# Performance work log

Measured on AMD Instinct MI355X. Metric: run time of the kernel, lower is better.

## Reference

```python
import math
import jax
import jax.numpy as jnp
from jax import lax

D_MODEL = 1024
BATCH = 8
SEQ = 4096
DEPTH = 4

GRID_W = 64
CTX_LEN = 256
N_MIXERS = 2
HEAD_DIM = 64
RWKV_HEADS = D_MODEL // HEAD_DIM
DECAY_LORA = 64
AAA_LORA = 64
MV_LORA = 32
GATE_LORA = 160
N_MIX_COEF = 6
DIFF_HEADS = D_MODEL // (2 * HEAD_DIM)
D_FF = 4 * D_MODEL
Q_BLOCK = 128
ROPE_THETA = 10000.0
ROPE_PAIRS = HEAD_DIM // 4
NORM_EPS = 1e-6
SUBLN_EPS = 1e-5
GN_EPS = 64e-5
N_RWKV = (DEPTH + 1) // 2
N_DIFF = DEPTH // 2
N_VRES = N_RWKV - 1


def _rmsnorm(x, g, eps=NORM_EPS):
    xf = x.astype(jnp.float32)
    y = xf * lax.rsqrt(jnp.mean(jnp.square(xf), axis=-1, keepdims=True) + eps)
    return (y * g).astype(x.dtype)


def _modulate(h, shift, scale):
    return h * (1 + scale) + shift


def _sqrelu_mlp(h, w1, w2):
    return jnp.square(jax.nn.relu(h @ w1)) @ w2


def _rope_tables(L):
    rows = L // GRID_W
    row = jnp.repeat(jnp.arange(rows, dtype=jnp.int32), GRID_W)
    col = jnp.tile(jnp.arange(GRID_W, dtype=jnp.int32), rows)
    inv = ROPE_THETA ** (-jnp.arange(ROPE_PAIRS, dtype=jnp.float32) / ROPE_PAIRS)
    ang_r = row.astype(jnp.float32)[:, None] * inv[None, :]
    ang_c = col.astype(jnp.float32)[:, None] * inv[None, :]
    return (jnp.cos(ang_r), jnp.sin(ang_r), jnp.cos(ang_c), jnp.sin(ang_c))


def _rope_half(x, cos, sin):
    x1, x2 = jnp.split(x, 2, axis=-1)
    return jnp.concatenate([x1 * cos - x2 * sin, x1 * sin + x2 * cos], axis=-1)


def _rope2d(x, rope):
    cos_r, sin_r, cos_c, sin_c = rope
    xr, xc = jnp.split(x, 2, axis=-1)
    return jnp.concatenate([_rope_half(xr, cos_r, sin_r), _rope_half(xc, cos_c, sin_c)], axis=-1).astype(x.dtype)


def _token_shift(h):
    z = jnp.zeros_like(h[:, :1])
    prev = jnp.concatenate([z, h[:, :-1]], axis=1)
    nxt = jnp.concatenate([h[:, 1:], z], axis=1)
    return 0.5 * (prev + nxt) - h


def _rwkv_features(h, mix, w_rkv, w0, w1, w2, a0, a1, a2, g1, g2, k_k, k_a, vres):
    B, T, _ = h.shape
    xx = _token_shift(h)
    xr, xw, xk, xv, xa, xg = (h + xx * mix[m] for m in range(N_MIX_COEF))
    r, k, v = jnp.einsum('sbtd,sde->sbte', jnp.stack([xr, xk, xv]), w_rkv)
    decays = tuple(
        jnp.exp(-jnp.exp(-jax.nn.softplus(-(w0[d] + jnp.tanh(xw @ w1[d]) @ w2[d]).astype(jnp.float32)) - 0.5))
        for d in range(2))
    gates = tuple(jax.nn.sigmoid(xg @ g1[d]) @ g2[d] for d in range(2))
    a = jax.nn.sigmoid(a0 + (xa @ a1) @ a2)
    if vres is not None:
        v_first, v0, v1, v2 = vres
        v = v + (v_first - v) * jax.nn.sigmoid(v0 + (xv @ v1) @ v2)
    kk = (k * k_k).reshape(B, T, RWKV_HEADS, HEAD_DIM)
    inv_norm = lax.rsqrt(jnp.maximum(jnp.sum(jnp.square(kk.astype(jnp.float32)), -1, keepdims=True), 1e-24))
    kk = (kk * inv_norm.astype(kk.dtype)).reshape(B, T, D_MODEL)
    k = k * (1 + (a - 1) * k_a)
    return (r, k, v, kk, a, decays, gates)


def _wkv_scan(r, decay, k, v, a_vec, b_vec, s0, reverse):
    B, T, _ = r.shape

    def to_steps(t):
        return jnp.moveaxis(t.astype(jnp.float32).reshape(B, T, RWKV_HEADS, HEAD_DIM), 1, 0)

    def step(S, inp):
        r_t, w_t, k_t, v_t, a_t, b_t = inp
        sa = jnp.einsum('bhvk,bhk->bhv', S, a_t)
        S = S * w_t[:, :, None, :] + sa[..., None] * b_t[:, :, None, :] + v_t[..., None] * k_t[:, :, None, :]
        return S, jnp.einsum('bhvk,bhk->bhv', S, r_t)

    s_fin, o = lax.scan(step, s0, tuple(to_steps(t) for t in (r, decay, k, v, a_vec, b_vec)), reverse=reverse)
    return s_fin, jnp.moveaxis(o, 0, 1).reshape(B, T, D_MODEL)


def _group_norm(o, g, b):
    B, T, _ = o.shape
    oh = o.astype(jnp.float32).reshape(B, T, RWKV_HEADS, HEAD_DIM)
    mu = jnp.mean(oh, axis=-1, keepdims=True)
    var = jnp.mean(jnp.square(oh - mu), axis=-1, keepdims=True)
    on = ((oh - mu) * lax.rsqrt(var + GN_EPS)).reshape(B, T, D_MODEL)
    return on * g + b


def _rwkv_output(f, o_f, o_b, r_k, ln_g, ln_b, w_o):
    r, k, v, _, _, _, gates = f
    B, T, _ = r.shape
    hs = (B, T, RWKV_HEADS, HEAD_DIM)
    bonus = (jnp.sum((r * k).reshape(hs) * r_k, axis=-1, keepdims=True) * v.reshape(hs)).reshape(B, T, D_MODEL)
    y_f = (_group_norm(o_f, ln_g, ln_b).astype(r.dtype) + bonus) * gates[0]
    y_b = (_group_norm(o_b, ln_g, ln_b).astype(r.dtype) + bonus) * gates[1]
    return (y_f + y_b) @ w_o


def _scan_dir(f, d, s_init, reverse):
    r, k, v, kk, a, decays, _ = f
    return _wkv_scan(r, decays[d], k, v, -kk, kk * a, s_init, reverse)


def _rwkv_mixer(h_lat, h_ctx, feat_params, out_params, vres_lat, vres_ctx, need_ctx_out):
    f_ctx = _rwkv_features(h_ctx, *feat_params, vres_ctx)
    f_lat = _rwkv_features(h_lat, *feat_params, vres_lat)
    s0 = jnp.zeros((h_lat.shape[0], RWKV_HEADS, HEAD_DIM, HEAD_DIM), jnp.float32)
    s_cf, o_cf = _scan_dir(f_ctx, 0, s0, False)
    _, o_lf = _scan_dir(f_lat, 0, s_cf, False)
    s_cb, o_cb = _scan_dir(f_ctx, 1, s0, True)
    _, o_lb = _scan_dir(f_lat, 1, s_cb, True)
    y_lat = _rwkv_output(f_lat, o_lf.astype(h_lat.dtype), o_lb.astype(h_lat.dtype), *out_params)
    y_ctx = _rwkv_output(f_ctx, o_cf.astype(h_ctx.dtype), o_cb.astype(h_ctx.dtype), *out_params) if need_ctx_out else None
    return y_lat, y_ctx, f_lat[2], f_ctx[2]


def _diff_attention(h_lat, h_ctx, w_qkv, w_o, lq1, lk1, lq2, lk2, subln_g, lambda_init, rope, need_ctx_out):
    B, L, _ = h_lat.shape

    def project(h):
        T = h.shape[1]
        q, k, v = jnp.split(h @ w_qkv, 3, axis=-1)
        q = q.reshape(B, T, DIFF_HEADS, 2, HEAD_DIM).transpose(0, 2, 3, 1, 4)
        k = k.reshape(B, T, DIFF_HEADS, 2, HEAD_DIM).transpose(0, 2, 3, 1, 4)
        v = v.reshape(B, T, DIFF_HEADS, 2 * HEAD_DIM).transpose(0, 2, 1, 3)
        return q, k, v

    q_l, k_l, v_l = project(h_lat)
    _, k_c, v_c = project(h_ctx) if not need_ctx_out else (None, None, None)
    if need_ctx_out:
        q_c, k_c, v_c = project(h_ctx)
    q_l = _rope2d(q_l, rope)
    k_l = _rope2d(k_l, rope)
    lam = (jnp.exp(jnp.sum(lq1 * lk1).astype(jnp.float32)) - jnp.exp(jnp.sum(lq2 * lk2).astype(jnp.float32))
           + lambda_init)
    scale = HEAD_DIM ** -0.5

    def combine(s):
        p = jax.nn.softmax(s.astype(jnp.float32) * scale, axis=-1)
        return p[:, :, 0] - lam * p[:, :, 1]

    def head_out(o):
        T = o.shape[1]
        o = _rmsnorm(o, subln_g, SUBLN_EPS) * (1 - lambda_init)
        return o.reshape(B, T, D_MODEL) @ w_o

    k_all = jnp.concatenate([k_l, k_c], axis=3)
    v_all = jnp.concatenate([v_l, v_c], axis=2)
    nb = L // Q_BLOCK
    q_blocks = q_l.reshape(B, DIFF_HEADS, 2, nb, Q_BLOCK, HEAD_DIM).transpose(3, 0, 1, 2, 4, 5)

    def block(qb):
        a = combine(jnp.einsum('bhsqd,bhskd->bhsqk', qb, k_all))
        return jnp.einsum('bhqk,bhkv->bhqv', a.astype(v_all.dtype), v_all)

    o_l = lax.map(block, q_blocks)
    o_l = o_l.transpose(1, 0, 3, 2, 4).reshape(B, L, DIFF_HEADS, 2 * HEAD_DIM)
    y_lat = head_out(o_l)
    y_ctx = None
    if need_ctx_out:
        a_c = combine(jnp.einsum('bhsqd,bhskd->bhsqk', q_c, k_c))
        o_c = jnp.einsum('bhqk,bhkv->bhqv', a_c.astype(v_c.dtype), v_c).transpose(0, 2, 1, 3)
        y_ctx = head_out(o_c)
    return y_lat, y_ctx


def setup_inputs(seed: int = 0) -> dict:
    key = jax.random.key(seed)
    ks = iter(jax.random.split(key, 48))
    D = D_MODEL

    def nrm(shape, s):
        return jax.random.normal(next(ks), shape, jnp.float32) * s

    def uni(shape, lo, hi):
        return jax.random.uniform(next(ks), shape, jnp.float32, lo, hi)

    return {
        'x': nrm((BATCH, SEQ, D), 1.0),
        'c': nrm((BATCH, D), 1.0),
        'ctx': nrm((BATCH, CTX_LEN, D), 1.0),
        'c_ctx': nrm((D,), 1.0),
        'ada_w': nrm((DEPTH, D, 6 * D), 0.5 * D ** -0.5),
        'ada_b': nrm((DEPTH, 6 * D), 0.01),
        'norm_g': 1.0 + nrm((DEPTH, 2, D), 0.02),
        'final_g': 1.0 + nrm((D,), 0.02),
        'rw_mix': uni((N_RWKV, N_MIX_COEF, D), 0.0, 1.0),
        'rw_w_rkv': nrm((N_RWKV, 3, D, D), D ** -0.5),
        'rw_w0': uni((N_RWKV, 2, D), -6.0, -1.0),
        'rw_w1': nrm((N_RWKV, 2, D, DECAY_LORA), D ** -0.5),
        'rw_w2': nrm((N_RWKV, 2, DECAY_LORA, D), 0.1 * DECAY_LORA ** -0.5),
        'rw_a0': nrm((N_RWKV, D), 0.1),
        'rw_a1': nrm((N_RWKV, D, AAA_LORA), D ** -0.5),
        'rw_a2': nrm((N_RWKV, AAA_LORA, D), 0.1 * AAA_LORA ** -0.5),
        'rw_g1': nrm((N_RWKV, 2, D, GATE_LORA), D ** -0.5),
        'rw_g2': nrm((N_RWKV, 2, GATE_LORA, D), GATE_LORA ** -0.5),
        'rw_kk': 0.85 + nrm((N_RWKV, D), 0.02),
        'rw_ka': 1.0 + nrm((N_RWKV, D), 0.02),
        'rw_rk': nrm((N_RWKV, RWKV_HEADS, HEAD_DIM), 0.1),
        'rw_ln_g': 1.0 + nrm((N_RWKV, D), 0.02),
        'rw_ln_b': nrm((N_RWKV, D), 0.01),
        'rw_w_o': nrm((N_RWKV, D, D), D ** -0.5),
        'rw_v0': 1.0 + nrm((N_VRES, D), 0.02),
        'rw_v1': nrm((N_VRES, D, MV_LORA), D ** -0.5),
        'rw_v2': nrm((N_VRES, MV_LORA, D), 0.1 * MV_LORA ** -0.5),
        'da_w_qkv': nrm((N_DIFF, D, 3 * D), D ** -0.5),
        'da_w_o': nrm((N_DIFF, D, D), D ** -0.5),
        'da_lq1': nrm((N_DIFF, HEAD_DIM), 0.1),
        'da_lk1': nrm((N_DIFF, HEAD_DIM), 0.1),
        'da_lq2': nrm((N_DIFF, HEAD_DIM), 0.1),
        'da_lk2': nrm((N_DIFF, HEAD_DIM), 0.1),
        'da_subln_g': 1.0 + nrm((N_DIFF, 2 * HEAD_DIM), 0.02),
        'mlp_w1': nrm((DEPTH, D, D_FF), D ** -0.5),
        'mlp_w2': nrm((DEPTH, D_FF, D), D_FF ** -0.5),
    }


def reference(x, c, ctx, c_ctx, ada_w, ada_b, norm_g, final_g,
              rw_mix, rw_w_rkv, rw_w0, rw_w1, rw_w2, rw_a0, rw_a1, rw_a2,
              rw_g1, rw_g2, rw_kk, rw_ka, rw_rk, rw_ln_g, rw_ln_b, rw_w_o,
              rw_v0, rw_v1, rw_v2,
              da_w_qkv, da_w_o, da_lq1, da_lk1, da_lq2, da_lk2, da_subln_g,
              mlp_w1, mlp_w2):
    L = x.shape[1]
    rope = _rope_tables(L)
    xc = ctx
    v_first_lat = None
    v_first_ctx = None
    for i in range(DEPTH):
        last = i == DEPTH - 1
        mod_lat = (jax.nn.silu(c) @ ada_w[i] + ada_b[i])[:, None, :]
        mod_ctx = jax.nn.silu(c_ctx) @ ada_w[i] + ada_b[i]
# ... rest of the reference not shown
```

## Files before the change

### kernel.hip

```cpp
#include <hip/hip_runtime.h>
#include <hip/hip_cooperative_groups.h>
#include <cstdio>
namespace cg = cooperative_groups;

#define DI __device__ __forceinline__
typedef unsigned short bf16_t;
using bf16x8 = __attribute__((ext_vector_type(8))) short;
using f32x16 = __attribute__((ext_vector_type(16))) float;
typedef __bf16 bfv2 __attribute__((ext_vector_type(2)));
typedef float fv2 __attribute__((ext_vector_type(2)));
#define MFMA32(a, b, c) __builtin_amdgcn_mfma_f32_32x32x16_bf16((a), (b), (c), 0, 0, 0)

constexpr int D = 1024, NB = 8, SL = 4096, CL = 256;
constexpr int NLAT = NB * SL, NCTX = NB * CL, NTOK = NLAT + NCTX;
constexpr int HROWS = NTOK / 2;
constexpr int TK = SL + CL;
constexpr size_t MiB = 1048576;
constexpr size_t OFF_W = 0, OFF_XC = 36 * MiB, OFF_MODS = 44 * MiB, OFF_MISC = 45 * MiB, OFF_VF = 46 * MiB, OFF_TR = 114 * MiB;
constexpr size_t W_RKV = 0;
constexpr size_t W_L1 = W_RKV + 3072ull * 2048;
constexpr size_t W_W2 = W_L1 + 640ull * 2048;
constexpr size_t W_A2 = W_W2 + 2ull * 65536;
constexpr size_t W_G2 = W_A2 + 65536;
constexpr size_t W_V2 = W_G2 + 2ull * 196608;
// ... 62 lines not shown
#pragma unroll
    for (int r = 0; r < 9; r++) acc[r] = make_float4(0.f, 0.f, 0.f, 0.f);
    const float* wp = p.ada_w + (size_t)layer * 1024 * 6144 + cb * 256 + q * 4;
    for (int k = w * 256; k < w * 256 + 256; k++) {
      float4 wv = *(const float4*)(wp + (size_t)k * 6144);
#pragma unroll
      for (int r = 0; r < 9; r++) {
        float s = sc[r * 1024 + k];
        acc[r].x += s * wv.x; acc[r].y += s * wv.y; acc[r].z += s * wv.z; acc[r].w += s * wv.w;
      }
    }
    __syncthreads();
    float4* red = (float4*)smem;
#pragma unroll
    for (int r = 0; r < 9; r++) red[(w * 9 + r) * 64 + q] = acc[r];
    __syncthreads();
    for (int i = tid; i < 9 * 64; i += 256) {
      int r = i / 64, qq = i % 64;
      float4 s0 = red[(0 * 9 + r) * 64 + qq], s1 = red[(1 * 9 + r) * 64 + qq], s2 = red[(2 * 9 + r) * 64 + qq], s3 = red[(3 * 9 + r) * 64 + qq];
      float4 bb = *(const float4*)(p.ada_b + layer * 6144 + cb * 256 + qq * 4);
      float4 o = make_float4(s0.x + s1.x + s2.x + s3.x + bb.x, s0.y + s1.y + s2.y + s3.y + bb.y, s0.z + s1.z + s2.z + s3.z + bb.z, s0.w + s1.w + s2.w + s3.w + bb.w);
      *(float4*)(mods + ((size_t)layer * 9 + r) * 6144 + cb * 256 + qq * 4) = o;
    }
  }
  if (blockIdx.x == gridDim.x - 1) {
    float* misc = (float*)(p.ws + OFF_MISC);
    for (int i = tid; i < 1024; i += 256) {
      int pos = i / 16, f = i % 16;
      float inv = powf(10000.f, -(float)f / 16.f);
      float ang = (float)pos * inv;
      misc[i] = cosf(ang);
      misc[1024 + i] = sinf(ang);
    }
    if (tid < 2) {
      float s1 = 0.f, s2 = 0.f;
      for (int k = 0; k < 64; k++) { s1 += p.da_lq1[tid * 64 + k] * p.da_lk1[tid * 64 + k]; s2 += p.da_lq2[tid * 64 + k] * p.da_lk2[tid * 64 + k]; }
      misc[2048 + tid] = expf(s1) - expf(s2) + lambda_init(2 * tid + 1);
    }
  }
  const size_t n4 = (size_t)NLAT * D / 4, c4 = (size_t)NCTX * D / 4;
  const float4* xs = (const float4*)p.x; float4* xo = (float4*)p.out;
  for (size_t i = (size_t)blockIdx.x * 256 + tid; i < n4; i += (size_t)gridDim.x * 256) xo[i] = xs[i];
  const float4* cs = (const float4*)p.ctx; float4* co = (float4*)(p.ws + OFF_XC);
  for (size_t i = (size_t)blockIdx.x * 256 + tid; i < c4; i += (size_t)gridDim.x * 256) co[i] = cs[i];
}

DI void conv_mat(const float* __restrict__ src, int K, int N, bf16_t* __restrict__ dst, int ldd, int koff, const float* __restrict__ scale,
                 int Kp, int Np, float* sm, int& base) {
  const int tidx = opaque_tid();
  const int tid = tidx;
  const int tk = Kp / 64, tn = Np / 64, nt = tk * tn;
  for (int t = first_tile(base); t < nt; t += gridDim.x) {
    const int k0 = (t / tn) * 64, n0 = (t % tn) * 64;
    __syncthreads();
#pragma unroll
    for (int i = 0; i < 4; i++) {
      int kr = (tid >> 4) + 16 * i, nc = (tid & 15) * 4;
      float4 v = make_float4(0.f, 0.f, 0.f, 0.f);
      if (src != nullptr && k0 + kr < K && n0 + nc < N) {
        v = *(const float4*)(src + (size_t)(k0 + kr) * N + n0 + nc);
        if (scale) { float s = scale[k0 + kr]; v.x *= s; v.y *= s; v.z *= s; v.w *= s; }
      }
      sm[kr * 65 + nc + 0] = v.x; sm[kr * 65 + nc + 1] = v.y; sm[kr * 65 + nc + 2] = v.z; sm[kr * 65 + nc + 3] = v.w;
    }
    __syncthreads();
    const int n = tid >> 2, kb = (tid & 3) * 16;
// ... 186 lines not shown
  for (int mi = 0; mi < 2; mi++)
#pragma unroll
    for (int ni = 0; ni < 2; ni++)
#pragma unroll
      for (int r = 0; r < 16; r++)
        es[(wm * 64 + mi * 32 + (r & 3) + 8 * (r >> 2) + 4 * (lane >> 5)) * EST + wn * 64 + ni * 32 + (lane & 31)] = acc[mi][ni][r];
}
#define EPI8_BEGIN                                                                   \
  {                                                                                  \
    float* es = (float*)smem;                                                        \
    acc_to_lds(acc, es);                                                             \
    __syncthreads();                                                                 \
    for (int pass = 0; pass < 8; pass++) {                                           \
      const int row = pass * 16 + (tidx >> 4), col = (tidx & 15) * 8;  \
      const float4 e_va = *(const float4*)(es + row * EST + col);                    \
      const float4 e_vb = *(const float4*)(es + row * EST + col + 4);                \
      float v[8] = {e_va.x, e_va.y, e_va.z, e_va.w, e_vb.x, e_vb.y, e_vb.z, e_vb.w};
#define EPI8_END                                                                     \
    }                                                                                \
    __syncthreads();                                                                 \
  }
DI uint4 pack8(const float (&v)[8]) { return make_uint4(pack2(v[0], v[1]), pack2(v[2], v[3]), pack2(v[4], v[5]), pack2(v[6], v[7])); }
DI void unpack8(const uint4 u, float (&v)[8]) {
  v[0] = lo_bf(u.x); v[1] = hi_bf(u.x); v[2] = lo_bf(u.y); v[3] = hi_bf(u.y); v[4] = lo_bf(u.z); v[5] = hi_bf(u.z); v[6] = lo_bf(u.w); v[7] = hi_bf(u.w);
}
DI void resid_update(float* xp, const float* gate, const float (&v)[8]) {
  float4 x0 = *(const float4*)xp, x1 = *(const float4*)(xp + 4);
  const float4 g0 = *(const float4*)gate, g1 = *(const float4*)(gate + 4);
  x0.x += g0.x * v[0]; x0.y += g0.y * v[1]; x0.z += g0.z * v[2]; x0.w += g0.w * v[3];
  x1.x += g1.x * v[4]; x1.y += g1.y * v[5]; x1.z += g1.z * v[6]; x1.w += g1.w * v[7];
  *(float4*)xp = x0; *(float4*)(xp + 4) = x1;
}

DI void phase_t1(const P& p, char* smem) {
  const int tidx = opaque_tid();
  const bf16_t* HX = (const bf16_t*)(p.ws + OFF_TR + TR_HX);
  const bf16_t* WL1 = (const bf16_t*)(p.ws + OFF_W) + W_L1;
  bf16_t* T1 = (bf16_t*)(p.ws + OFF_TR + TR_T1);
  for (int t = blockIdx.x; t < 136 * 5; t += gridDim.x) {
    const int nt = t % 5, lt = t / 5;
    f32x16 acc[2][2];
    gemm_mainloop(HX + (size_t)lt * 128 * 2048, 2048, WL1 + (size_t)nt * 128 * 2048, 2048, 2048, smem, acc);
    EPI8_BEGIN
      const int c = nt * 128 + col;
      if (c < 128) {
#pragma unroll
        for (int e = 0; e < 8; e++) v[e] = tanhf(v[e]);
      } else if (c >= 192 && c < 576) {
#pragma unroll
        for (int e = 0; e < 8; e++) v[e] = sigmoidf_(v[e]);
      }
      *(uint4*)(T1 + (size_t)(lt * 128 + row) * 640 + c) = pack8(v);
    EPI8_END
  }
}

DI void phase_feat(const P& p, int layer, int hf, char* smem) {
  const int tidx = opaque_tid();
  const int j = layer / 2;
  const bf16_t* W = (const bf16_t*)(p.ws + OFF_W);
  const bf16_t* HX = (const bf16_t*)(p.ws + OFF_TR + TR_HX);
  const bf16_t* T1 = (const bf16_t*)(p.ws + OFF_TR + TR_T1);
  bf16_t* VF = (bf16_t*)(p.ws + OFF_VF);
  for (int t = blockIdx.x; t < 136 * 24; t += gridDim.x) {
    const int mg = t / (8 * 24), rem = t % (8 * 24);
    const int nt = rem / 8, lt = mg * 8 + (rem % 8);
    const int s = nt / 8, n0 = (nt % 8) * 128;
    const int gt = half_gtile(hf, lt);
    f32x16 acc[2][2];
    bf16_t* outp = (bf16_t*)(p.ws + OFF_TR + (s == 0 ? TR_R : (s == 1 ? TR_K : TR_V)));
    if (s == 2 && j > 0) {
      gemm_mainloop(T1 + (size_t)lt * 128 * 640 + 576, 640, W + W_V2 + (size_t)n0 * 64, 64, 64, smem, acc);
      const float* v0 = p.rw_v0 + (size_t)(j - 1) * 1024;
      EPI8_BEGIN
        const int c = n0 + col;
#pragma unroll
        for (int e = 0; e < 8; e++) v[e] = sigmoidf_(v0[c + e] + v[e]);
        *(uint4*)(outp + (size_t)(lt * 128 + row) * 1024 + c) = pack8(v);
      EPI8_END
    }
    gemm_mainloop(HX + (size_t)lt * 128 * 2048, 2048, W + W_RKV + ((size_t)s * 1024 + n0) * 2048, 2048, 2048, smem, acc);
    if (s < 2) {
      EPI8_BEGIN
        *(uint4*)(outp + (size_t)(lt * 128 + row) * 1024 + n0 + col) = pack8(v);
      EPI8_END
    } else if (j == 0) {
      EPI8_BEGIN
        const uint4 u = pack8(v);
        *(uint4*)(outp + (size_t)(lt * 128 + row) * 1024 + n0 + col) = u;
        *(uint4*)(VF + (size_t)(gt * 128 + row) * 1024 + n0 + col) = u;
      EPI8_END
    } else {
      EPI8_BEGIN
        const size_t oi = (size_t)(lt * 128 + row) * 1024 + n0 + col;
        float sg[8], vf[8];
        unpack8(*(const uint4*)(outp + oi), sg);
        unpack8(*(const uint4*)(VF + (size_t)(gt * 128 + row) * 1024 + n0 + col), vf);
#pragma unroll
        for (int e = 0; e < 8; e++) v[e] = v[e] + (vf[e] - v[e]) * sg[e];
        *(uint4*)(outp + oi) = pack8(v);
      EPI8_END
    }
  }
  for (int t = blockIdx.x; t < 136 * 40; t += gridDim.x) {
    const int lt = t / 40, nt = t % 40;
    const int s = nt / 8, n0 = (nt % 8) * 128;
    f32x16 acc[2][2];
    if (s == 0) {
      gemm_mainloop(T1 + (size_t)lt * 128 * 640 + 128, 640, W + W_A2 + (size_t)n0 * 64, 64, 64, smem, acc);
      bf16_t* outp = (bf16_t*)(p.ws + OFF_TR + TR_A);
      const float* a0 = p.rw_a0 + (size_t)j * 1024;
      EPI8_BEGIN
#pragma unroll
        for (int e = 0; e < 8; e++) v[e] = sigmoidf_(a0[n0 + col + e] + v[e]);
        *(uint4*)(outp + (size_t)(lt * 128 + row) * 1024 + n0 + col) = pack8(v);
      EPI8_END
    } else if (s < 3) {
      const int d = s - 1;
      gemm_mainloop(T1 + (size_t)lt * 128 * 640 + d * 64, 640, W + W_W2 + (size_t)d * 65536 + (size_t)n0 * 64, 64, 64, smem, acc);
      bf16_t* outp = (bf16_t*)(p.ws + OFF_TR + (d ? TR_WL1 : TR_WL0));
      const float* w0 = p.rw_w0 + ((size_t)j * 2 + d) * 1024;
      EPI8_BEGIN
#pragma unroll
        for (int e = 0; e < 8; e++) {
          const float z = -(w0[n0 + col + e] + v[e]);
          const float sp = fmaxf(z, 0.f) + log1pf(__expf(-fabsf(z)));
          v[e] = -__expf(-sp - 0.5f);
        }
        *(uint4*)(outp + (size_t)(lt * 128 + row) * 1024 + n0 + col) = pack8(v);
      EPI8_END
    } else {
      const int d = s - 3;
      gemm_mainloop(T1 + (size_t)lt * 128 * 640 + 192 + d * 192, 640, W + W_G2 + (size_t)d * 196608 + (size_t)n0 * 192, 192, 192, smem, acc);
      bf16_t* outp = (bf16_t*)(p.ws + OFF_TR + (d ? TR_G1 : TR_G0));
      EPI8_BEGIN
        *(uint4*)(outp + (size_t)(lt * 128 + row) * 1024 + n0 + col) = pack8(v);
      EPI8_END
    }
// ... 152 lines not shown
      const int w = e >> 1;
      of[e] = (e & 1) ? hi_bf(aof[w]) : lo_bf(aof[w]);
      obv[e] = (e & 1) ? hi_bf(aob[w]) : lo_bf(aob[w]);
      const float r = (e & 1) ? hi_bf(ar[w]) : lo_bf(ar[w]);
      const float k = (e & 1) ? hi_bf(ak[w]) : lo_bf(ak[w]);
      const float a = (e & 1) ? hi_bf(aa[w]) : lo_bf(aa[w]);
      sf += of[e]; sf2 += of[e] * of[e]; sb += obv[e]; sb2 += obv[e] * obv[e];
      br += r * k * (1.f + (a - 1.f) * ka[e]) * rk[e];
    }
#pragma unroll
    for (int o = 1; o < 8; o <<= 1) { sf += __shfl_xor(sf, o); sf2 += __shfl_xor(sf2, o); sb += __shfl_xor(sb, o); sb2 += __shfl_xor(sb2, o); br += __shfl_xor(br, o); }
    const float muf = sf * (1.f / 64.f), mub = sb * (1.f / 64.f);
    const float rsf = rsqrtf(fmaxf(sf2 * (1.f / 64.f) - muf * muf, 0.f) + 64e-5f);
    const float rsb = rsqrtf(fmaxf(sb2 * (1.f / 64.f) - mub * mub, 0.f) + 64e-5f);
    float y[8];
#pragma unroll
    for (int e = 0; e < 8; e++) {
      const int w = e >> 1;
      const float v = (e & 1) ? hi_bf(av[w]) : lo_bf(av[w]);
      const float g0 = (e & 1) ? hi_bf(ag0[w]) : lo_bf(ag0[w]);
      const float g1 = (e & 1) ? hi_bf(ag1[w]) : lo_bf(ag1[w]);
      const float bonus = br * v;
      y[e] = ((of[e] - muf) * rsf * lg[e] + lb[e] + bonus) * g0 + ((obv[e] - mub) * rsb * lg[e] + lb[e] + bonus) * g1;
    }
    *(uint4*)(G0 + off) = make_uint4(pack2(y[0], y[1]), pack2(y[2], y[3]), pack2(y[4], y[5]), pack2(y[6], y[7]));
  }
}

DI void phase_rw_out(const P& p, int layer, int hf, char* smem) {
  const int tidx = opaque_tid();
  const bf16_t* Y = (const bf16_t*)(p.ws + OFF_TR + TR_G0);
  const bf16_t* WO = (const bf16_t*)(p.ws + OFF_W) + W_WO;
  const int nlt = (layer == 3) ? 128 : 136;
  for (int t = blockIdx.x; t < nlt * 8; t += gridDim.x) {
    const int lt = t / 8, n0 = (t % 8) * 128;
    const int gt = half_gtile(hf, lt);
    f32x16 acc[2][2];
    gemm_mainloop(Y + (size_t)lt * 128 * 1024, 1024, WO + (size_t)n0 * 1024, 1024, 1024, smem, acc);
    const float* gate = mods_ptr(p, layer, mod_row(gt * 128)) + 2048 + n0;
    float* xr = resid_row(p, gt * 128) + n0;
    EPI8_BEGIN
      resid_update(xr + (size_t)row * D + col, gate + col, v);
    EPI8_END
  }
}

DI void phase_mlp1(const P& p, int layer, char* smem) {
  const int tidx = opaque_tid();
  const bf16_t* H2 = (const bf16_t*)(p.ws + OFF_TR + TR_H2);
  const bf16_t* W1 = (const bf16_t*)(p.ws + OFF_W) + W_M1;
  bf16_t* HID = (bf16_t*)(p.ws + OFF_TR + TR_HID);
  const int nmt = (layer == 3) ? 256 : 272;
  const int ngrp = nmt / 16;
  for (int t = blockIdx.x; t < nmt * 32; t += gridDim.x) {
    const int mg = t / (16 * 32), rem = t % (16 * 32);
    const int nt = rem / 16, gt = mg * 16 + (rem % 16);
    (void)ngrp;
    f32x16 acc[2][2];
    gemm_mainloop(H2 + (size_t)gt * 128 * 1024, 1024, W1 + (size_t)nt * 128 * 1024, 1024, 1024, smem, acc);
    EPI8_BEGIN
#pragma unroll
      for (int e = 0; e < 8; e++) { const float rl = fmaxf(v[e], 0.f); v[e] = rl * rl; }
      *(uint4*)(HID + (size_t)(gt * 128 + row) * 4096 + nt * 128 + col) = pack8(v);
    EPI8_END
  }
}
DI void phase_mlp2(const P& p, int layer, char* smem) {
  const int tidx = opaque_tid();
  const bf16_t* HID = (const bf16_t*)(p.ws + OFF_TR + TR_HID);
  const bf16_t* W2 = (const bf16_t*)(p.ws + OFF_W) + W_M2;
  const int nmt = (layer == 3) ? 256 : 272;
  for (int t = blockIdx.x; t < nmt * 8; t += gridDim.x) {
    const int gt = t / 8, n0 = (t % 8) * 128;
    f32x16 acc[2][2];
    gemm_mainloop(HID + (size_t)gt * 128 * 4096, 4096, W2 + (size_t)n0 * 4096, 4096, 4096, smem, acc);
    const float* gate = mods_ptr(p, layer, mod_row(gt * 128)) + 5120 + n0;
    float* xr = resid_row(p, gt * 128) + n0;
    EPI8_BEGIN
      resid_update(xr + (size_t)row * D + col, gate + col, v);
    EPI8_END
  }
}

DI void phase_qkv(const P& p, char* smem) {
  const int tidx = opaque_tid();
  const bf16_t* H = (const bf16_t*)(p.ws + OFF_TR + TR_H);
  const bf16_t* WQ = (const bf16_t*)(p.ws + OFF_W) + W_QKV;
  bf16_t* Q = (bf16_t*)(p.ws + OFF_TR + TR_Q);
  bf16_t* Kb = (bf16_t*)(p.ws + OFF_TR + TR_KK);
  bf16_t* VT = (bf16_t*)(p.ws + OFF_TR + TR_VT);
  const float* cosT = (const float*)(p.ws + OFF_MISC);
  const float* sinT = cosT + 1024;
  for (int t = blockIdx.x; t < 272 * 24; t += gridDim.x) {
    const int mg = t / (16 * 24), rem = t % (16 * 24);
    const int nt = rem / 16, gt = mg * 16 + (rem % 16);
    f32x16 acc[2][2];
    gemm_mainloop(H + (size_t)gt * 128 * 1024, 1024, WQ + (size_t)nt * 128 * 1024, 1024, 1024, smem, acc);
    const bool lat = gt < 256;
    const int b = lat ? gt / 32 : (gt - 256) / 2;
    const int t0 = lat ? (gt % 32) * 128 : (gt - 256) % 2 * 128;
    const int tq0 = lat ? t0 : SL + t0;
    const int typ = nt / 8, h = nt % 8;
    if (typ < 2) {
      bf16_t* dst = typ == 0 ? Q : Kb;
      const float qs = typ == 0 ? 0.125f * 1.44269504088896f : 1.f;
      EPI8_BEGIN
        const int sidx = col >> 6, d0 = col & 63;
        if (lat) {
          const float4 pa = *(const float4*)(es + row * EST + (col ^ 16));
          const float4 pb = *(const float4*)(es + row * EST + (col ^ 16) + 4);
          const float pr[8] = {pa.x, pa.y, pa.z, pa.w, pb.x, pb.y, pb.z, pb.w};
          const int tt = t0 + row;
          const int pos = (d0 < 32) ? (tt >> 6) : (tt & 63);
          const float4 ca = *(const float4*)(cosT + pos * 16 + (d0 & 8)), cb = *(const float4*)(cosT + pos * 16 + (d0 & 8) + 4);
          const float4 sa = *(const float4*)(sinT + pos * 16 + (d0 & 8)), sb = *(const float4*)(sinT + pos * 16 + (d0 & 8) + 4);
          const float cs[8] = {ca.x, ca.y, ca.z, ca.w, cb.x, cb.y, cb.z, cb.w};
          const float sn[8] = {sa.x, sa.y, sa.z, sa.w, sb.x, sb.y, sb.z, sb.w};
          const float sgn = (d0 & 16) ? 1.f : -1.f;
#pragma unroll
          for (int e = 0; e < 8; e++) v[e] = v[e] * cs[e] + sgn * pr[e] * sn[e];
        }
#pragma unroll
        for (int e = 0; e < 8; e++) v[e] *= qs;
        *(uint4*)(dst + ((size_t)((b * 8 + h) * 2 + sidx) * TK + tq0 + row) * 64 + d0) = pack8(v);
      EPI8_END
    } else {
      float* es = (float*)smem;
      acc_to_lds(acc, es);
      __syncthreads();
      for (int pass = 0; pass < 8; pass++) {
        const int d = tidx & 127, tg = pass * 2 + (tidx >> 7);
        float v[8];
#pragma unroll
        for (int e = 0; e < 8; e++) v[e] = es[(tg * 8 + e) * EST + d];
        *(uint4*)(VT + ((size_t)(b * 8 + h) * 128 + d) * TK + tq0 + tg * 8) = pack8(v);
      }
      __syncthreads();
    }
  }
}

typedef _Float16 hv2 __attribute__((ext_vector_type(2)));
DI unsigned packh2(float a, float b) { hv2 r = {(_Float16)a, (_Float16)b}; return __builtin_bit_cast(unsigned, r); }
DI float lo_h(unsigned u) { hv2 r = __builtin_bit_cast(hv2, u); return (float)r[0]; }
DI float hi_h(unsigned u) { hv2 r = __builtin_bit_cast(hv2, u); return (float)r[1]; }

DI void phase_attn(const P& p, int layer, char* smem) {
  const int tidx = opaque_tid();
  const int j = layer / 2;
  const bool ctxq = layer != 3;
  const bf16_t* Q = (const bf16_t*)(p.ws + OFF_TR + TR_Q);
  const bf16_t* Kb = (const bf16_t*)(p.ws + OFF_TR + TR_KK);
  const bf16_t* VT = (const bf16_t*)(p.ws + OFF_TR + TR_VT);
  bf16_t* O = (bf16_t*)(p.ws + OFF_TR + TR_H);
  const float lam = ((const float*)(p.ws + OFF_MISC))[2048 + j];
  const float oml = 1.f - lambda_init(layer);
  const float* subg = p.da_subln_g + (size_t)j * 128;
  bf16_t* sK = (bf16_t*)smem;
  bf16_t* sV = sK + 2 * 64 * LDT;
  const int tid = tidx, lane = tid & 63, w = tid >> 6, g = lane >> 5, l31 = lane & 31;
  const int nitems = 2048 + (ctxq ? 128 : 0);
  for (int item = blockIdx.x; item < nitems; item += gridDim.x) {
    int b, h, q0, kbeg, ntiles;
    if (item < 2048) { b = item >> 8; h = (item >> 5) & 7; q0 = (item & 31) * 128; kbeg = 0; ntiles = TK / 64; }
    else { const int it = item - 2048; b = it >> 4; h = (it >> 1) & 7; q0 = SL + (it & 1) * 128; kbeg = SL; ntiles = CL / 64; }
    const bf16_t* Vp0 = VT + (size_t)(b * 8 + h) * 128 * TK;
    const int tq = q0 + w * 32 + l31;
    const size_t grow = tq < SL ? (size_t)b * SL + tq : (size_t)NLAT + (size_t)b * CL + (tq - SL);
    bf16_t* op = O + grow * 1024 + h * 128;
    for (int s = 0; s < 2; s++) {
      const bf16_t* Kp0 = Kb + (size_t)((b * 8 + h) * 2 + s) * TK * 64;
      const bf16_t* Qp = Q + ((size_t)((b * 8 + h) * 2 + s) * TK + tq) * 64 + g * 8;
      bf16x8 qf[4];
#pragma unroll
      for (int kk = 0; kk < 4; kk++) qf[kk] = *(const bf16x8*)(Qp + kk * 16);
      f32x16 o[4];
#pragma unroll
      for (int db = 0; db < 4; db++)
#pragma unroll
        for (int r = 0; r < 16; r++) o[db][r] = 0.f;
      float m = -1e30f, l = 0.f;
      uint4 rk0, rk1, rv0, rv1, rv2, rv3;
      const unsigned kvo = (unsigned)((tid >> 3) * 64 + (tid & 7) * 8);
      const unsigned vvo = (unsigned)((tid >> 3) * TK + (tid & 7) * 8);
      const unsigned sko = (unsigned)((tid >> 3) * LDT + (tid & 7) * 8);
#define ISSUE_KV(kt_)                                                             \
      {                                                                           \
        const bf16_t* kb_ = Kp0 + (size_t)(kbeg + (kt_) * 64) * 64;               \
        const bf16_t* vb_ = Vp0 + (kbeg + (kt_) * 64);                            \
        rk0 = *(const uint4*)(kb_ + kvo);                                         \
        rk1 = *(const uint4*)(kb_ + (kvo + 32u * 64u));                           \
        rv0 = *(const uint4*)(vb_ + vvo);                                         \
        rv1 = *(const uint4*)(vb_ + (vvo + 32u * (unsigned)TK));                  \
        rv2 = *(const uint4*)(vb_ + (vvo + 64u * (unsigned)TK));                  \
        rv3 = *(const uint4*)(vb_ + (vvo + 96u * (unsigned)TK));                  \
      }
#define STAGE_KV(buf_)                                                            \
      {                                                                           \
        bf16_t* ks_ = sK + (buf_) * 64 * LDT + sko;                               \
        bf16_t* vs_ = sV + (buf_) * 128 * LDT + sko;                              \
        *(uint4*)(ks_) = rk0;                                                     \
        *(uint4*)(ks_ + 32 * LDT) = rk1;                                          \
        *(uint4*)(vs_) = rv0;                                                     \
        *(uint4*)(vs_ + 32 * LDT) = rv1;                                          \
        *(uint4*)(vs_ + 64 * LDT) = rv2;                                          \
        *(uint4*)(vs_ + 96 * LDT) = rv3;                                          \
      }
      __syncthreads();
      ISSUE_KV(0);
      STAGE_KV(0);
      __syncthreads();
      for (int kt = 0; kt < ntiles; kt++) {
        const int buf = kt & 1;
        const bool more = kt + 1 < ntiles;
        if (more) ISSUE_KV(kt + 1);
        __builtin_amdgcn_sched_barrier(0);
        const bf16_t* kS = sK + buf * 64 * LDT;
        const bf16_t* vS = sV + buf * 128 * LDT;
#pragma unroll
        for (int kb = 0; kb < 2; kb++) {
          f32x16 st;
#pragma unroll
          for (int r = 0; r < 16; r++) st[r] = 0.f;
#pragma unroll
          for (int kk = 0; kk < 4; kk++) {
            const bf16x8 kf = *(const bf16x8*)(kS + (kb * 32 + l31) * LDT + kk * 16 + g * 8);
            st = MFMA32(kf, qf[kk], st);
          }
          float mx = st[0];
#pragma unroll
          for (int r = 1; r < 16; r++) mx = fmaxf(mx, st[r]);
          mx = fmaxf(mx, __shfl_xor(mx, 32));
          if (__any(mx > m + 8.f)) {
            const float mn = (mx > m + 8.f) ? mx : m;
            const float al = exp2f(m - mn);
            m = mn;
            l *= al;
#pragma unroll
            for (int db = 0; db < 4; db++)
#pragma unroll
              for (int r = 0; r < 16; r++) o[db][r] *= al;
          }
          float ls = 0.f;
          bf16x8 pk[2];
#pragma unroll
          for (int hh = 0; hh < 2; hh++) {
            float e[8];
#pragma unroll
            for (int i = 0; i < 8; i++) { e[i] = exp2f(st[hh * 8 + i] - m); ls += e[i]; }
            const uint4 u = make_uint4(pack2(e[0], e[1]), pack2(e[2], e[3]), pack2(e[4], e[5]), pack2(e[6], e[7]));
            pk[hh] = __builtin_bit_cast(bf16x8, u);
          }
          l += ls;
#pragma unroll
          for (int db = 0; db < 4; db++)
#pragma unroll
            for (int hh = 0; hh < 2; hh++) {
              const bf16_t* vp = vS + (db * 32 + l31) * LDT + kb * 32 + hh * 16 + 4 * g;
              const uint2 lo = *(const uint2*)vp;
              const uint2 hi = *(const uint2*)(vp + 8);
              const uint4 u = make_uint4(lo.x, lo.y, hi.x, hi.y);
              o[db] = MFMA32(__builtin_bit_cast(bf16x8, u), pk[hh], o[db]);
            }
        }
        __builtin_amdgcn_sched_barrier(0);
        if (more) STAGE_KV(buf ^ 1);
        __syncthreads();
      }
      const float lt = l + __shfl_xor(l, 32);
      if (s == 0) {
        const float inv = 1.f / lt;
#pragma unroll
        for (int db = 0; db < 4; db++)
#pragma unroll
          for (int rq = 0; rq < 4; rq++) {
            const int d = db * 32 + 8 * rq + 4 * g;
            *(uint2*)(op + d) = make_uint2(packh2(o[db][4 * rq] * inv, o[db][4 * rq + 1] * inv), packh2(o[db][4 * rq + 2] * inv, o[db][4 * rq + 3] * inv));
          }
      } else {
        const float inv = lam / lt;
        float ssq = 0.f;
#pragma unroll
        for (int db = 0; db < 4; db++)
#pragma unroll
          for (int rq = 0; rq < 4; rq++) {
            const int d = db * 32 + 8 * rq + 4 * g;
            const uint2 u0 = *(const uint2*)(op + d);
            const float a0 = lo_h(u0.x) - o[db][4 * rq] * inv, a1 = hi_h(u0.x) - o[db][4 * rq + 1] * inv;
            const float a2 = lo_h(u0.y) - o[db][4 * rq + 2] * inv, a3 = hi_h(u0.y) - o[db][4 * rq + 3] * inv;
            o[db][4 * rq] = a0; o[db][4 * rq + 1] = a1; o[db][4 * rq + 2] = a2; o[db][4 * rq + 3] = a3;
            ssq += a0 * a0 + a1 * a1 + a2 * a2 + a3 * a3;
          }
        ssq += __shfl_xor(ssq, 32);
        const float rs = rsqrtf(ssq * (1.f / 128.f) + 1e-5f) * oml;
#pragma unroll
        for (int db = 0; db < 4; db++)
#pragma unroll
          for (int rq = 0; rq < 4; rq++) {
            const int d = db * 32 + 8 * rq + 4 * g;
            const float4 sg = *(const float4*)(subg + d);
            *(uint2*)(op + d) = make_uint2(pack2(o[db][4 * rq] * rs * sg.x, o[db][4 * rq + 1] * rs * sg.y),
                                           pack2(o[db][4 * rq + 2] * rs * sg.z, o[db][4 * rq + 3] * rs * sg.w));
          }
      }
    }
  }
}

DI void phase_at_out(const P& p, int layer, char* smem) {
  const int tidx = opaque_tid();
  const bf16_t* O = (const bf16_t*)(p.ws + OFF_TR + TR_H);
  const bf16_t* WO = (const bf16_t*)(p.ws + OFF_W) + W_WO;
  const int nmt = (layer == 3) ? 256 : 272;
  for (int t = blockIdx.x; t < nmt * 8; t += gridDim.x) {
    const int gt = t / 8, n0 = (t % 8) * 128;
    f32x16 acc[2][2];
    gemm_mainloop(O + (size_t)gt * 128 * 1024, 1024, WO + (size_t)n0 * 1024, 1024, 1024, smem, acc);
    const float* gate = mods_ptr(p, layer, mod_row(gt * 128)) + 2048 + n0;
    float* xr = resid_row(p, gt * 128) + n0;
    EPI8_BEGIN
      resid_update(xr + (size_t)row * D + col, gate + col, v);
    EPI8_END
  }
}

DI void phase_final(const P& p) {
  const int tidx = opaque_tid();
  const int lane = tidx & 63, wv = tidx >> 6;
  for (int row = blockIdx.x * 4 + wv; row < NLAT; row += gridDim.x * 4) {
    float* xr = p.out + (size_t)row * D;
    float4 v[4];
    float ss = 0.f;
#pragma unroll
    for (int jx = 0; jx < 4; jx++) { v[jx] = *(const float4*)(xr + jx * 256 + lane * 4); ss += v[jx].x * v[jx].x + v[jx].y * v[jx].y + v[jx].z * v[jx].z + v[jx].w * v[jx].w; }
    ss = wave_sum(ss);
    const float rs = rsqrtf(ss * (1.f / 1024.f) + 1e-6f);
#pragma unroll
    for (int jx = 0; jx < 4; jx++) {
      const float4 g = *(const float4*)(p.final_g + jx * 256 + lane * 4);
      *(float4*)(xr + jx * 256 + lane * 4) = make_float4(v[jx].x * rs * g.x, v[jx].y * rs * g.y, v[jx].z * rs * g.z, v[jx].w * rs * g.w);
    }
  }
}

#define XB_TMO      128
#define XB_XCNT(j)  (256  + 64 * (j))
#define XB_XSUB(j)  (1280 + 64 * (j))
#define XB_XGEN(j)  (2304 + 64 * (j))
// ... 107 lines not shown
      body;                                          \
    }                                                \
    step++;                                          \
    if (only < 0) GSYNC();                         \
  }
#ifndef DUP
#define DUP 0
#endif
#define STEPD(id, body)                              \
  {                                                  \
    if (only < 0 || only == step) {                  \
      P q;                                           \
      load_params(q, s_tbl);                         \
      body;                                          \
      if (DUP == id) { __syncthreads(); body; }      \
    }                                                \
    step++;                                          \
    if (only < 0) GSYNC();                           \
  }
  STEP(phase_init(q, smem));
  for (int layer = 0; layer < 4; layer++) {
    STEPD(1, phase_conv(q, layer, smem));
    if ((layer & 1) == 0) {
      for (int hf = 0; hf < 2; hf++) {
        STEP(phase_prep(q, layer, 0, hf, true, (bf16_t*)(q.ws + OFF_TR + TR_HX), 2048, false));
        STEPD(3, phase_t1(q, smem));
        STEPD(4, phase_feat(q, layer, hf, smem));
        STEPD(5, phase_scan(q, layer, smem));
        STEP(phase_combine(q, layer));
        STEP(phase_rw_out(q, layer, hf, smem));
      }
    } else {
      STEP(phase_prep(q, layer, 0, -1, false, (bf16_t*)(q.ws + OFF_TR + TR_H), 1024, false));
      STEPD(7, phase_qkv(q, smem));
      STEPD(8, phase_attn(q, layer, smem));
      STEP(phase_at_out(q, layer, smem));
    }
    STEP(phase_prep(q, layer, 1, -1, false, (bf16_t*)(q.ws + OFF_TR + TR_H2), 1024, layer == 3));
    STEPD(9, phase_mlp1(q, layer, smem));
    STEP(phase_mlp2(q, layer, smem));
  }
  STEP(phase_final(q));
}

#ifndef MULTI_LAUNCH
#define MULTI_LAUNCH 0
#endif
constexpr int NSTEPS = 1 + 2 * (1 + 12 + 3) + 2 * (1 + 4 + 3) + 1;

extern "C" void kernel_launch(void* const* d_in, const int* in_sizes, int n_in, void* d_out, int out_size, void* d_ws, size_t ws_size,
                              hipStream_t stream) {
  static int grid_blocks = 0;
  if (!grid_blocks) {
    int dev = 0, cus = 0, per_cu = 0;
    hipGetDevice(&dev);
    hipDeviceGetAttribute(&cus, hipDeviceAttributeMultiprocessorCount, dev);
    hipOccupancyMaxActiveBlocksPerMultiprocessor(&per_cu, mega, 256, 0);
    if (per_cu < 1) per_cu = 1;
    if (per_cu > 2) per_cu = 2;
    grid_blocks = cus * per_cu;
  }
  P p{};
  const float** fp = (const float**)&p;
  for (int i = 0; i < 36; i++) fp[i] = (const float*)d_in[i];
  p.out = (float*)d_out;
  p.ws = (char*)d_ws;
  p.pad = 0;
// ... 16 lines not shown
```

Before: 13.94 ms.

## Add XCD-aware tile mapping to GEMMs and attention, and use a Cauchy-Schwarz softmax bound

Every GEMM phase now maps tile indices so that each XCD works on a contiguous 8-row super-tile block, which should improve L2 reuse of A and B tiles within an XCD. Attention items are also grouped per XCD by batch-head. In attention the online-softmax max tracking and rescaling is replaced by a fixed per-row offset, -|q|*max|k|, where max|k|^2 is gathered by atomicMax in the QKV epilogue. The kernel also pads the V LDS layout (LDV=68) and batches the LDS loads ahead of the MFMAs. The fixed bound may underflow exp2 when the true scores are far below it, which risks losing accuracy.

```diff
diff --git a/kernel.hip b/kernel.hip
--- a/kernel.hip
+++ b/kernel.hip
@@ -118,6 +118,7 @@
       misc[i] = cosf(ang);
       misc[1024 + i] = sinf(ang);
     }
+    misc[4096 + tid] = 0.f;
     if (tid < 2) {
       float s1 = 0.f, s2 = 0.f;
       for (int k = 0; k < 64; k++) { s1 += p.da_lq1[tid * 64 + k] * p.da_lk1[tid * 64 + k]; s2 += p.da_lq2[tid * 64 + k] * p.da_lk2[tid * 64 + k]; }
@@ -370,6 +371,20 @@
   *(float4*)xp = x0; *(float4*)(xp + 4) = x1;
 }
 
+DI bool xcd_tile(int t, int Mt, int Nt, int& mt, int& nt) {
+  const int G = gridDim.x, spx = G >> 3, tn = spx >> 3;
+  const int r = t % G, round = t / G;
+  const int xcd = r & 7, li = r >> 3;
+  const int smn = Mt >> 3, snn = Nt / tn;
+  const int st = round * 8 + xcd;
+  if (st >= smn * snn) return false;
+  const int smi = st % smn, sni = st / smn;
+  mt = smi * 8 + (li & 7);
+  nt = sni * tn + (li >> 3);
+  return true;
+}
+DI int xcd_rounds(int Mt, int Nt) { const int tn = gridDim.x >> 6; return ((Mt >> 3) * (Nt / tn) + 7) >> 3; }
+
 DI void phase_t1(const P& p, char* smem) {
   const int tidx = opaque_tid();
   const bf16_t* HX = (const bf16_t*)(p.ws + OFF_TR + TR_HX);
@@ -400,9 +415,9 @@
   const bf16_t* HX = (const bf16_t*)(p.ws + OFF_TR + TR_HX);
   const bf16_t* T1 = (const bf16_t*)(p.ws + OFF_TR + TR_T1);
   bf16_t* VF = (bf16_t*)(p.ws + OFF_VF);
-  for (int t = blockIdx.x; t < 136 * 24; t += gridDim.x) {
-    const int mg = t / (8 * 24), rem = t % (8 * 24);
-    const int nt = rem / 8, lt = mg * 8 + (rem % 8);
+  for (int t = blockIdx.x; t < xcd_rounds(136, 24) * (int)gridDim.x; t += gridDim.x) {
+    int lt, nt;
+    if (!xcd_tile(t, 136, 24, lt, nt)) continue;
     const int s = nt / 8, n0 = (nt % 8) * 128;
     const int gt = half_gtile(hf, lt);
     f32x16 acc[2][2];
@@ -440,8 +455,9 @@
       EPI8_END
     }
   }
-  for (int t = blockIdx.x; t < 136 * 40; t += gridDim.x) {
-    const int lt = t / 40, nt = t % 40;
+  for (int t = blockIdx.x; t < xcd_rounds(136, 40) * (int)gridDim.x; t += gridDim.x) {
+    int lt, nt;
+    if (!xcd_tile(t, 136, 40, lt, nt)) continue;
     const int s = nt / 8, n0 = (nt % 8) * 128;
     f32x16 acc[2][2];
     if (s == 0) {
@@ -660,8 +676,10 @@
   const bf16_t* Y = (const bf16_t*)(p.ws + OFF_TR + TR_G0);
   const bf16_t* WO = (const bf16_t*)(p.ws + OFF_W) + W_WO;
   const int nlt = (layer == 3) ? 128 : 136;
-  for (int t = blockIdx.x; t < nlt * 8; t += gridDim.x) {
-    const int lt = t / 8, n0 = (t % 8) * 128;
+  for (int t = blockIdx.x; t < xcd_rounds(nlt, 8) * (int)gridDim.x; t += gridDim.x) {
+    int lt, nt_;
+    if (!xcd_tile(t, nlt, 8, lt, nt_)) continue;
+    const int n0 = nt_ * 128;
     const int gt = half_gtile(hf, lt);
     f32x16 acc[2][2];
     gemm_mainloop(Y + (size_t)lt * 128 * 1024, 1024, WO + (size_t)n0 * 1024, 1024, 1024, smem, acc);
@@ -680,10 +698,10 @@
   bf16_t* HID = (bf16_t*)(p.ws + OFF_TR + TR_HID);
   const int nmt = (layer == 3) ? 256 : 272;
   const int ngrp = nmt / 16;
-  for (int t = blockIdx.x; t < nmt * 32; t += gridDim.x) {
-    const int mg = t / (16 * 32), rem = t % (16 * 32);
-    const int nt = rem / 16, gt = mg * 16 + (rem % 16);
-    (void)ngrp;
+  (void)ngrp;
+  for (int t = blockIdx.x; t < xcd_rounds(nmt, 32) * (int)gridDim.x; t += gridDim.x) {
+    int gt, nt;
+    if (!xcd_tile(t, nmt, 32, gt, nt)) continue;
     f32x16 acc[2][2];
     gemm_mainloop(H2 + (size_t)gt * 128 * 1024, 1024, W1 + (size_t)nt * 128 * 1024, 1024, 1024, smem, acc);
     EPI8_BEGIN
@@ -698,8 +716,10 @@
   const bf16_t* HID = (const bf16_t*)(p.ws + OFF_TR + TR_HID);
   const bf16_t* W2 = (const bf16_t*)(p.ws + OFF_W) + W_M2;
   const int nmt = (layer == 3) ? 256 : 272;
-  for (int t = blockIdx.x; t < nmt * 8; t += gridDim.x) {
-    const int gt = t / 8, n0 = (t % 8) * 128;
+  for (int t = blockIdx.x; t < xcd_rounds(nmt, 8) * (int)gridDim.x; t += gridDim.x) {
+    int gt, nt_;
+    if (!xcd_tile(t, nmt, 8, gt, nt_)) continue;
+    const int n0 = nt_ * 128;
     f32x16 acc[2][2];
     gemm_mainloop(HID + (size_t)gt * 128 * 4096, 4096, W2 + (size_t)n0 * 4096, 4096, 4096, smem, acc);
     const float* gate = mods_ptr(p, layer, mod_row(gt * 128)) + 5120 + n0;
@@ -710,7 +730,7 @@
   }
 }
 
-DI void phase_qkv(const P& p, char* smem) {
+DI void phase_qkv(const P& p, int layer, char* smem) {
   const int tidx = opaque_tid();
   const bf16_t* H = (const bf16_t*)(p.ws + OFF_TR + TR_H);
   const bf16_t* WQ = (const bf16_t*)(p.ws + OFF_W) + W_QKV;
@@ -719,9 +739,9 @@
   bf16_t* VT = (bf16_t*)(p.ws + OFF_TR + TR_VT);
   const float* cosT = (const float*)(p.ws + OFF_MISC);
   const float* sinT = cosT + 1024;
-  for (int t = blockIdx.x; t < 272 * 24; t += gridDim.x) {
-    const int mg = t / (16 * 24), rem = t % (16 * 24);
-    const int nt = rem / 16, gt = mg * 16 + (rem % 16);
+  for (int t = blockIdx.x; t < xcd_rounds(272, 24) * (int)gridDim.x; t += gridDim.x) {
+    int gt, nt;
+    if (!xcd_tile(t, 272, 24, gt, nt)) continue;
     f32x16 acc[2][2];
     gemm_mainloop(H + (size_t)gt * 128 * 1024, 1024, WQ + (size_t)nt * 128 * 1024, 1024, 1024, smem, acc);
     const bool lat = gt < 256;
@@ -732,6 +752,7 @@
     if (typ < 2) {
       bf16_t* dst = typ == 0 ? Q : Kb;
       const float qs = typ == 0 ? 0.125f * 1.44269504088896f : 1.f;
+      float kmx = 0.f;
       EPI8_BEGIN
         const int sidx = col >> 6, d0 = col & 63;
         if (lat) {
@@ -750,8 +771,24 @@
         }
 #pragma unroll
         for (int e = 0; e < 8; e++) v[e] *= qs;
-        *(uint4*)(dst + ((size_t)((b * 8 + h) * 2 + sidx) * TK + tq0 + row) * 64 + d0) = pack8(v);
+        const uint4 pk_ = pack8(v);
+        *(uint4*)(dst + ((size_t)((b * 8 + h) * 2 + sidx) * TK + tq0 + row) * 64 + d0) = pk_;
+        if (typ == 1) {
+          float rv_[8];
+          unpack8(pk_, rv_);
+          float ssq_ = 0.f;
+#pragma unroll
+          for (int e = 0; e < 8; e++) ssq_ += rv_[e] * rv_[e];
+          ssq_ += __shfl_xor(ssq_, 1); ssq_ += __shfl_xor(ssq_, 2); ssq_ += __shfl_xor(ssq_, 4);
+          kmx = fmaxf(kmx, ssq_);
+        }
       EPI8_END
+      if (typ == 1) {
+        kmx = fmaxf(kmx, __shfl_xor(kmx, 16));
+        kmx = fmaxf(kmx, __shfl_xor(kmx, 32));
+        if ((tidx & 55) == 0)
+          atomicMax((unsigned*)(p.ws + OFF_MISC) + 4096 + (layer >> 1) * 128 + (b * 8 + h) * 2 + ((tidx >> 3) & 1), __float_as_uint(kmx));
+      }
     } else {
       float* es = (float*)smem;
       acc_to_lds(acc, es);
@@ -782,13 +819,27 @@
   const bf16_t* VT = (const bf16_t*)(p.ws + OFF_TR + TR_VT);
   bf16_t* O = (bf16_t*)(p.ws + OFF_TR + TR_H);
   const float lam = ((const float*)(p.ws + OFF_MISC))[2048 + j];
+  const float* kmax2 = (const float*)(p.ws + OFF_MISC) + 4096 + j * 128;
   const float oml = 1.f - lambda_init(layer);
   const float* subg = p.da_subln_g + (size_t)j * 128;
+  constexpr int LDV = 68;
   bf16_t* sK = (bf16_t*)smem;
   bf16_t* sV = sK + 2 * 64 * LDT;
   const int tid = tidx, lane = tid & 63, w = tid >> 6, g = lane >> 5, l31 = lane & 31;
   const int nitems = 2048 + (ctxq ? 128 : 0);
-  for (int item = blockIdx.x; item < nitems; item += gridDim.x) {
+  const int spx = gridDim.x >> 3, gpr = spx >> 5;
+  const int lat_rounds = 64 / (8 * gpr);
+  for (int it0 = blockIdx.x; it0 < lat_rounds * (int)gridDim.x + (ctxq ? 128 : 0); it0 += gridDim.x) {
+    int item;
+    if (it0 < lat_rounds * (int)gridDim.x) {
+      const int r = it0 % (int)gridDim.x, round = it0 / (int)gridDim.x;
+      const int xcd = r & 7, li = r >> 3;
+      const int bh = (round * 8 + xcd) * gpr + (li >> 5);
+      item = bh * 32 + (li & 31);
+    } else {
+      item = 2048 + (it0 - lat_rounds * (int)gridDim.x);
+    }
+    (void)nitems;
     int b, h, q0, kbeg, ntiles;
     if (item < 2048) { b = item >> 8; h = (item >> 5) & 7; q0 = (item & 31) * 128; kbeg = 0; ntiles = TK / 64; }
     else { const int it = item - 2048; b = it >> 4; h = (it >> 1) & 7; q0 = SL + (it & 1) * 128; kbeg = SL; ntiles = CL / 64; }
@@ -800,18 +851,29 @@
       const bf16_t* Kp0 = Kb + (size_t)((b * 8 + h) * 2 + s) * TK * 64;
       const bf16_t* Qp = Q + ((size_t)((b * 8 + h) * 2 + s) * TK + tq) * 64 + g * 8;
       bf16x8 qf[4];
-#pragma unroll
-      for (int kk = 0; kk < 4; kk++) qf[kk] = *(const bf16x8*)(Qp + kk * 16);
+      float qss = 0.f;
+#pragma unroll
+      for (int kk = 0; kk < 4; kk++) {
+        const uint4 u = *(const uint4*)(Qp + kk * 16);
+        qf[kk] = __builtin_bit_cast(bf16x8, u);
+        float qv[8];
+        unpack8(u, qv);
+#pragma unroll
+        for (int e = 0; e < 8; e++) qss += qv[e] * qv[e];
+      }
+      qss += __shfl_xor(qss, 32);
+      const float nmq = -sqrtf(qss * kmax2[(b * 8 + h) * 2 + s]);
       f32x16 o[4];
 #pragma unroll
       for (int db = 0; db < 4; db++)
 #pragma unroll
         for (int r = 0; r < 16; r++) o[db][r] = 0.f;
-      float m = -1e30f, l = 0.f;
+      float l = 0.f;
       uint4 rk0, rk1, rv0, rv1, rv2, rv3;
       const unsigned kvo = (unsigned)((tid >> 3) * 64 + (tid & 7) * 8);
       const unsigned vvo = (unsigned)((tid >> 3) * TK + (tid & 7) * 8);
       const unsigned sko = (unsigned)((tid >> 3) * LDT + (tid & 7) * 8);
+      const unsigned svo = (unsigned)((tid >> 3) * LDV + (tid & 7) * 8);
 #define ISSUE_KV(kt_)                                                             \
       {                                                                           \
         const bf16_t* kb_ = Kp0 + (size_t)(kbeg + (kt_) * 64) * 64;               \
@@ -823,16 +885,14 @@
         rv2 = *(const uint4*)(vb_ + (vvo + 64u * (unsigned)TK));                  \
         rv3 = *(const uint4*)(vb_ + (vvo + 96u * (unsigned)TK));                  \
       }
+#define ST_V(ptr_, r_) { *(uint2*)(ptr_) = make_uint2(r_.x, r_.y); *(uint2*)((ptr_) + 4) = make_uint2(r_.z, r_.w); }
 #define STAGE_KV(buf_)                                                            \
       {                                                                           \
         bf16_t* ks_ = sK + (buf_) * 64 * LDT + sko;                               \
-        bf16_t* vs_ = sV + (buf_) * 128 * LDT + sko;                              \
+        bf16_t* vs_ = sV + (buf_) * 128 * LDV + svo;                              \
         *(uint4*)(ks_) = rk0;                                                     \
         *(uint4*)(ks_ + 32 * LDT) = rk1;                                          \
-        *(uint4*)(vs_) = rv0;                                                     \
-        *(uint4*)(vs_ + 32 * LDT) = rv1;                                          \
-        *(uint4*)(vs_ + 64 * LDT) = rv2;                                          \
-        *(uint4*)(vs_ + 96 * LDT) = rv3;                                          \
+        ST_V(vs_, rv0); ST_V(vs_ + 32 * LDV, rv1); ST_V(vs_ + 64 * LDV, rv2); ST_V(vs_ + 96 * LDV, rv3); \
       }
       __syncthreads();
       ISSUE_KV(0);
@@ -844,52 +904,43 @@
         if (more) ISSUE_KV(kt + 1);
         __builtin_amdgcn_sched_barrier(0);
         const bf16_t* kS = sK + buf * 64 * LDT;
-        const bf16_t* vS = sV + buf * 128 * LDT;
+        const bf16_t* vS = sV + buf * 128 * LDV;
 #pragma unroll
         for (int kb = 0; kb < 2; kb++) {
+          bf16x8 kf[4];
+#pragma unroll
+          for (int kk = 0; kk < 4; kk++) kf[kk] = *(const bf16x8*)(kS + (kb * 32 + l31) * LDT + kk * 16 + g * 8);
+          __builtin_amdgcn_sched_barrier(0);
           f32x16 st;
 #pragma unroll
-          for (int r = 0; r < 16; r++) st[r] = 0.f;
-#pragma unroll
-          for (int kk = 0; kk < 4; kk++) {
-            const bf16x8 kf = *(const bf16x8*)(kS + (kb * 32 + l31) * LDT + kk * 16 + g * 8);
-            st = MFMA32(kf, qf[kk], st);
-          }
-          float mx = st[0];
-#pragma unroll
-          for (int r = 1; r < 16; r++) mx = fmaxf(mx, st[r]);
-          mx = fmaxf(mx, __shfl_xor(mx, 32));
-          if (__any(mx > m + 8.f)) {
-            const float mn = (mx > m + 8.f) ? mx : m;
-            const float al = exp2f(m - mn);
-            m = mn;
-            l *= al;
-#pragma unroll
-            for (int db = 0; db < 4; db++)
-#pragma unroll
-              for (int r = 0; r < 16; r++) o[db][r] *= al;
-          }
+          for (int r = 0; r < 16; r++) st[r] = nmq;
+#pragma unroll
+          for (int kk = 0; kk < 4; kk++) st = MFMA32(kf[kk], qf[kk], st);
           float ls = 0.f;
           bf16x8 pk[2];
 #pragma unroll
           for (int hh = 0; hh < 2; hh++) {
             float e[8];
 #pragma unroll
-            for (int i = 0; i < 8; i++) { e[i] = exp2f(st[hh * 8 + i] - m); ls += e[i]; }
+            for (int i = 0; i < 8; i++) { e[i] = __builtin_amdgcn_exp2f(st[hh * 8 + i]); ls += e[i]; }
             const uint4 u = make_uint4(pack2(e[0], e[1]), pack2(e[2], e[3]), pack2(e[4], e[5]), pack2(e[6], e[7]));
             pk[hh] = __builtin_bit_cast(bf16x8, u);
           }
           l += ls;
 #pragma unroll
-          for (int db = 0; db < 4; db++)
-#pragma unroll
-            for (int hh = 0; hh < 2; hh++) {
-              const bf16_t* vp = vS + (db * 32 + l31) * LDT + kb * 32 + hh * 16 + 4 * g;
+          for (int hh = 0; hh < 2; hh++) {
+            uint4 vf[4];
+#pragma unroll
+            for (int db = 0; db < 4; db++) {
+              const bf16_t* vp = vS + (db * 32 + l31) * LDV + kb * 32 + hh * 16 + 4 * g;
               const uint2 lo = *(const uint2*)vp;
               const uint2 hi = *(const uint2*)(vp + 8);
-              const uint4 u = make_uint4(lo.x, lo.y, hi.x, hi.y);
-              o[db] = MFMA32(__builtin_bit_cast(bf16x8, u), pk[hh], o[db]);
+              vf[db] = make_uint4(lo.x, lo.y, hi.x, hi.y);
             }
+            __builtin_amdgcn_sched_barrier(0);
+#pragma unroll
+            for (int db = 0; db < 4; db++) o[db] = MFMA32(__builtin_bit_cast(bf16x8, vf[db]), pk[hh], o[db]);
+          }
         }
         __builtin_amdgcn_sched_barrier(0);
         if (more) STAGE_KV(buf ^ 1);
@@ -940,8 +991,10 @@
   const bf16_t* O = (const bf16_t*)(p.ws + OFF_TR + TR_H);
   const bf16_t* WO = (const bf16_t*)(p.ws + OFF_W) + W_WO;
   const int nmt = (layer == 3) ? 256 : 272;
-  for (int t = blockIdx.x; t < nmt * 8; t += gridDim.x) {
-    const int gt = t / 8, n0 = (t % 8) * 128;
+  for (int t = blockIdx.x; t < xcd_rounds(nmt, 8) * (int)gridDim.x; t += gridDim.x) {
+    int gt, nt_;
+    if (!xcd_tile(t, nmt, 8, gt, nt_)) continue;
+    const int n0 = nt_ * 128;
     f32x16 acc[2][2];
     gemm_mainloop(O + (size_t)gt * 128 * 1024, 1024, WO + (size_t)n0 * 1024, 1024, 1024, smem, acc);
     const float* gate = mods_ptr(p, layer, mod_row(gt * 128)) + 2048 + n0;
@@ -1115,7 +1168,7 @@
       }
     } else {
       STEP(phase_prep(q, layer, 0, -1, false, (bf16_t*)(q.ws + OFF_TR + TR_H), 1024, false));
-      STEPD(7, phase_qkv(q, smem));
+      STEPD(7, phase_qkv(q, layer, smem));
       STEPD(8, phase_attn(q, layer, smem));
       STEP(phase_at_out(q, layer, smem));
     }
```

Result: faster. 13.21 ms (-5.2%).
